# Performance work log

Measured on AMD Instinct MI355X. Metric: run time of the kernel, lower is better.

Reference implementation:

```python
"""Hybrid decoder trunk (DEPTH layers), parallel gated branches, Griffin-style merge.

Inputs:
  x: (BATCH, SEQ, D_MODEL) residual stream
  p: (DEPTH, BATCH, SEQ, PLE_DIM) per-layer input embeddings
  parameters stacked over a leading DEPTH axis (rpe_table and final_norm_g shared).
Each layer: h = RMSNorm(x); one combined input projection of h whose columns are
partitioned among (A) MoBA block-sparse attention q/k/v + SiLU gate path,
(B) sliding-window GQA with sinks q/k/v + SiLU gate path, (C) conv + RG-LRU
input + SiLU gate path, and 3 per-channel sigmoid merge gates. Each branch output
(BRANCH_WIDTH wide) is multiplied by SiLU(gate path), projected to D_MODEL,
weighted by its sigmoid merge gate, summed, passed through one output projection
and added to x. Then x += sigmoid(RMSNorm(x) W_pg) * (p[i] W_pp).
A T5 relative-position bias table (32 buckets x all attention heads) is shared by
all layers and added to the logits of both attention branches.
Output: RMSNorm(x_final), shape (BATCH, SEQ, D_MODEL).
"""
import math
import jax, jax.numpy as jnp
from jax import lax
import numpy as np


D_MODEL = 2048
BATCH = 4
SEQ = 4096
DEPTH = 2

PLE_DIM = 256
N_BRANCH = 3
BRANCH_WIDTH = D_MODEL // 2
A_HEADS = 8
A_HEAD_DIM = BRANCH_WIDTH // A_HEADS
MOBA_BLOCK = 256
MOBA_TOPK = 3
MOBA_CHUNK = 32
B_Q_HEADS = 16
B_KV_HEADS = 4
B_HEAD_DIM = BRANCH_WIDTH // B_Q_HEADS
B_KV_WIDTH = B_KV_HEADS * B_HEAD_DIM
WINDOW = 128
C_BLOCKS = 8
C_BLOCK_DIM = BRANCH_WIDTH // C_BLOCKS
CONV_WIDTH = 4
LRU_C = 8.0
RPE_BUCKETS = 32
RPE_MAX_DIST = 128
RPE_HEADS = A_HEADS + B_Q_HEADS
EPS = 1e-6
NEG = -1e30
IN_SPLIT_SIZES = (BRANCH_WIDTH, BRANCH_WIDTH, BRANCH_WIDTH, BRANCH_WIDTH,
                  BRANCH_WIDTH, B_KV_WIDTH, B_KV_WIDTH, BRANCH_WIDTH,
                  BRANCH_WIDTH, BRANCH_WIDTH,
                  N_BRANCH * D_MODEL)
IN_WIDTH = sum(IN_SPLIT_SIZES)


def rmsnorm(x, g):
    xf = x.astype(jnp.float32)
    y = xf * lax.rsqrt(jnp.mean(xf * xf, axis=-1, keepdims=True) + EPS)
    return (y * g.astype(jnp.float32)).astype(x.dtype)


def t5_bucket(dist):
    n = jnp.maximum(dist, 0)
    max_exact = RPE_BUCKETS // 2
    large = max_exact + (jnp.log(jnp.maximum(n, 1).astype(jnp.float32) / max_exact)
                         / math.log(RPE_MAX_DIST / max_exact)
                         * (RPE_BUCKETS - max_exact)).astype(jnp.int32)
    large = jnp.minimum(large, RPE_BUCKETS - 1)
    return jnp.where(n < max_exact, n, large)


def moba_attention(q, k, v, table):
    bsz, seq, nh, dh = q.shape
    L = MOBA_BLOCK
    nb = -(-seq // L)
    pad = nb * L - seq
    scale = dh ** -0.5
    qh = q.transpose(0, 2, 1, 3)
    kb = jnp.pad(k, ((0, 0), (0, pad), (0, 0), (0, 0))).reshape(bsz, nb, L, nh, dh).transpose(0, 3, 1, 2, 4)
    vb = jnp.pad(v, ((0, 0), (0, pad), (0, 0), (0, 0))).reshape(bsz, nb, L, nh, dh).transpose(0, 3, 1, 2, 4)
    qblk = jnp.arange(seq) // L
    n_sel = min(MOBA_TOPK, nb - 1)
    if n_sel > 0:
        kmean = jnp.mean(kb.astype(jnp.float32), axis=3)
        gate = jnp.einsum('bhsd,bhnd->bhsn', qh.astype(jnp.float32), kmean)
        past = jnp.arange(nb)[None, :] < qblk[:, None]
        gate = jnp.where(past, gate, NEG)
        _, sel = lax.top_k(gate, n_sel)
    bi = jnp.arange(bsz)[:, None, None, None]
    hi = jnp.arange(nh)[None, :, None, None]

    def chunk(c):
        start = c * MOBA_CHUNK
        qc = lax.dynamic_slice_in_dim(qh, start, MOBA_CHUNK, axis=2)
        qpos = start + jnp.arange(MOBA_CHUNK)
        j = start // L
        k_own = lax.dynamic_index_in_dim(kb, j, axis=2, keepdims=False)
        v_own = lax.dynamic_index_in_dim(vb, j, axis=2, keepdims=False)
        dist = qpos[:, None] - (j * L + jnp.arange(L))[None, :]
        s_own = jnp.einsum('bhcd,bhld->bhcl', qc, k_own, preferred_element_type=jnp.float32) * scale
        s_own = s_own + table[:, t5_bucket(dist)].astype(jnp.float32)
        s_own = jnp.where(dist >= 0, s_own, NEG)
        if n_sel == 0:
            p_own = jax.nn.softmax(s_own, axis=-1).astype(v.dtype)
            return jnp.einsum('bhcl,bhld->bhcd', p_own, v_own)
        idx = lax.dynamic_slice_in_dim(sel, start, MOBA_CHUNK, axis=2)
        k_g = kb[bi, hi, idx]
        v_g = vb[bi, hi, idx]
        dist_g = qpos[None, None, :, None, None] - (idx[..., None] * L + jnp.arange(L))
        s_g = jnp.einsum('bhcd,bhcnld->bhcnl', qc, k_g, preferred_element_type=jnp.float32) * scale
        s_g = s_g + table[hi[..., None], t5_bucket(dist_g)].astype(jnp.float32)
        s_g = jnp.where((idx < j)[..., None], s_g, NEG)
        logits = jnp.concatenate([s_g.reshape(bsz, nh, MOBA_CHUNK, n_sel * L), s_own], axis=-1)
        p = jax.nn.softmax(logits, axis=-1).astype(v.dtype)
        p_g = p[..., :n_sel * L].reshape(bsz, nh, MOBA_CHUNK, n_sel, L)
        p_own = p[..., n_sel * L:]
        return (jnp.einsum('bhcnl,bhcnld->bhcd', p_g, v_g)
                + jnp.einsum('bhcl,bhld->bhcd', p_own, v_own))

    out = lax.map(chunk, jnp.arange(seq // MOBA_CHUNK))
    return out.transpose(1, 0, 3, 2, 4).reshape(bsz, seq, nh * dh)


def swa_attention(q, k, v, sinks, table):
    bsz, seq, hq, dh = q.shape
    hkv = k.shape[2]
    grp = hq // hkv
    W = WINDOW
    nb = seq // W
    scale = dh ** -0.5
    qb = q.reshape(bsz, nb, W, hkv, grp, dh)
    kb = k.reshape(bsz, nb, W, hkv, dh)
    vb = v.reshape(bsz, nb, W, hkv, dh)
    kband = jnp.concatenate([jnp.pad(kb, ((0, 0), (1, 0), (0, 0), (0, 0), (0, 0)))[:, :-1], kb], axis=2)
    vband = jnp.concatenate([jnp.pad(vb, ((0, 0), (1, 0), (0, 0), (0, 0), (0, 0)))[:, :-1], vb], axis=2)
    s = jnp.einsum('bnqhgd,bnlhd->bhgnql', qb, kband, preferred_element_type=jnp.float32) * scale
    koff = jnp.arange(2 * W) - W
    dist = jnp.arange(W)[:, None] - koff[None, :]
    bias = table[t5_bucket(dist)].transpose(2, 0, 1).reshape(hkv, grp, 1, W, 2 * W)
    s = s + bias.astype(jnp.float32)
    kpos = jnp.arange(nb)[:, None, None] * W + koff[None, None, :]
    mask = (dist >= 0)[None] & (dist < W)[None] & (kpos >= 0)
    s = jnp.where(mask, s, NEG)
    sink_col = jnp.broadcast_to(sinks.astype(jnp.float32).reshape(1, hkv, grp, 1, 1, 1), s.shape[:-1] + (1,))
    p = jax.nn.softmax(jnp.concatenate([s, sink_col], axis=-1), axis=-1)[..., :-1].astype(v.dtype)
    out = jnp.einsum('bhgnql,bnlhd->bnqhgd', p, vband)
    return out.reshape(bsz, seq, hq * dh)


def rglru_branch(xc, conv_w, conv_b, w_r, b_r, w_i, b_i, lam):
    bsz, seq, ch = xc.shape
    conv = lax.conv_general_dilated(xc, conv_w.reshape(CONV_WIDTH, 1, ch), window_strides=(1,),
                                    padding=[(CONV_WIDTH - 1, 0)], dimension_numbers=('NWC', 'WIO', 'NWC'),
                                    feature_group_count=ch) + conv_b
    xb = conv.reshape(bsz, seq, C_BLOCKS, C_BLOCK_DIM)
    r = jax.nn.sigmoid((jnp.einsum('bsnc,ncd->bsnd', xb, w_r).reshape(bsz, seq, ch) + b_r).astype(jnp.float32))
    i = jax.nn.sigmoid((jnp.einsum('bsnc,ncd->bsnd', xb, w_i).reshape(bsz, seq, ch) + b_i).astype(jnp.float32))
    log_a = -LRU_C * r * jax.nn.softplus(-lam.astype(jnp.float32))
    a = jnp.exp(log_a)
    b = jnp.sqrt(jnp.maximum(-jnp.expm1(2.0 * log_a), 0.0)) * (i * conv.astype(jnp.float32))

    def combine(left, right):
        a1, b1 = left
        a2, b2 = right
        return a1 * a2, a2 * b1 + b2

    _, h = lax.associative_scan(combine, (a, b), axis=1)
    return h.astype(xc.dtype)


def mixer_layer(x, p_i, rpe_table, norm_g, w_in, sinks, conv_w, conv_b, w_r, b_r, w_i, b_i, lam,
                w_br, w_out, ple_norm_g, w_pg, w_pp):
    bsz, seq, _ = x.shape
    h = rmsnorm(x, norm_g)
    proj = h @ w_in
    cuts = [int(c) for c in np.cumsum(IN_SPLIT_SIZES)[:-1]]
    qa, ka, va, ga, qb, kb, vb, gb, xc, gc, mg = jnp.split(proj, cuts, axis=-1)
    ya = moba_attention(qa.reshape(bsz, seq, A_HEADS, A_HEAD_DIM), ka.reshape(bsz, seq, A_HEADS, A_HEAD_DIM),
                        va.reshape(bsz, seq, A_HEADS, A_HEAD_DIM), rpe_table[:, :A_HEADS].T)
    yb = swa_attention(qb.reshape(bsz, seq, B_Q_HEADS, B_HEAD_DIM), kb.reshape(bsz, seq, B_KV_HEADS, B_HEAD_DIM),
                       vb.reshape(bsz, seq, B_KV_HEADS, B_HEAD_DIM), sinks, rpe_table[:, A_HEADS:])
    yc = rglru_branch(xc, conv_w, conv_b, w_r, b_r, w_i, b_i, lam)
    y = jnp.stack([ya * jax.nn.silu(ga), yb * jax.nn.silu(gb), yc * jax.nn.silu(gc)], axis=2)
    y_d = jnp.einsum('bsnc,ncd->bsnd', y, w_br)
    gates = jax.nn.sigmoid(mg.reshape(bsz, seq, N_BRANCH, D_MODEL))
    merged = jnp.einsum('bsnd,bsnd->bsd', gates, y_d)
    x = x + merged @ w_out
    x = x + jax.nn.sigmoid(rmsnorm(x, ple_norm_g) @ w_pg) * (p_i @ w_pp)
    return x


def setup_inputs(seed: int = 0) -> dict:
    key = jax.random.key(seed)
    ks = jax.random.split(key, 20)
    f32 = jnp.float32
    nrm = lambda k, shape, s: jax.random.normal(k, shape, f32) * s
    a8 = jax.random.uniform(ks[12], (DEPTH, BRANCH_WIDTH), f32, 0.9, 0.999)
    a = a8 ** (1.0 / LRU_C)
    lam = jnp.log(a) - jnp.log1p(-a)
    return {
        'x': nrm(ks[0], (BATCH, SEQ, D_MODEL), 1.0),
        'p': nrm(ks[1], (DEPTH, BATCH, SEQ, PLE_DIM), 1.0),
        'rpe_table': nrm(ks[2], (RPE_BUCKETS, RPE_HEADS), 0.1),
        'norm_g': 1.0 + nrm(ks[3], (DEPTH, D_MODEL), 0.02),
        'w_in': nrm(ks[4], (DEPTH, D_MODEL, IN_WIDTH), D_MODEL ** -0.5),
        'sinks': nrm(ks[5], (DEPTH, B_Q_HEADS), 0.5),
        'conv_w': nrm(ks[6], (DEPTH, CONV_WIDTH, BRANCH_WIDTH), CONV_WIDTH ** -0.5),
        'conv_b': nrm(ks[7], (DEPTH, BRANCH_WIDTH), 0.01),
        'w_r': nrm(ks[8], (DEPTH, C_BLOCKS, C_BLOCK_DIM, C_BLOCK_DIM), C_BLOCK_DIM ** -0.5),
        'b_r': nrm(ks[9], (DEPTH, BRANCH_WIDTH), 0.01),
        'w_i': nrm(ks[10], (DEPTH, C_BLOCKS, C_BLOCK_DIM, C_BLOCK_DIM), C_BLOCK_DIM ** -0.5),
        'b_i': nrm(ks[11], (DEPTH, BRANCH_WIDTH), 0.01),
        'lam': lam,
        'w_br': nrm(ks[13], (DEPTH, N_BRANCH, BRANCH_WIDTH, D_MODEL), BRANCH_WIDTH ** -0.5),
        'w_out': nrm(ks[14], (DEPTH, D_MODEL, D_MODEL), D_MODEL ** -0.5),
        'ple_norm_g': 1.0 + nrm(ks[15], (DEPTH, D_MODEL), 0.02),
        'w_pg': nrm(ks[16], (DEPTH, D_MODEL, D_MODEL), D_MODEL ** -0.5),
        'w_pp': nrm(ks[17], (DEPTH, PLE_DIM, D_MODEL), PLE_DIM ** -0.5),
        'final_norm_g': 1.0 + nrm(ks[18], (D_MODEL,), 0.02),
    }


def reference(x, p, rpe_table, norm_g, w_in, sinks, conv_w, conv_b, w_r, b_r, w_i, b_i, lam,
              w_br, w_out, ple_norm_g, w_pg, w_pp, final_norm_g):
    for i in range(DEPTH):
        x = mixer_layer(x, p[i], rpe_table, norm_g[i], w_in[i], sinks[i], conv_w[i], conv_b[i],
                        w_r[i], b_r[i], w_i[i], b_i[i], lam[i], w_br[i], w_out[i],
                        ple_norm_g[i], w_pg[i], w_pp[i])
    return rmsnorm(x, final_norm_g)
```

## Files before the change

kernel.hip:

```cpp
#include <hip/hip_runtime.h>
#include <hip/hip_cooperative_groups.h>
#include <cstdio>
#include <cstdint>
namespace cg = cooperative_groups;

#define LAS __attribute__((address_space(3)))
typedef unsigned short bf16_t;
typedef short bf16x8 __attribute__((ext_vector_type(8)));
typedef float f32x4 __attribute__((ext_vector_type(4)));
typedef float f32x2 __attribute__((ext_vector_type(2)));
typedef float f32x16 __attribute__((ext_vector_type(16)));
typedef unsigned u32x4 __attribute__((ext_vector_type(4)));
typedef unsigned u32x2 __attribute__((ext_vector_type(2)));
typedef __bf16 bf16x2_t __attribute__((ext_vector_type(2)));

constexpr int BATCH = 4, SEQ = 4096, DM = 2048, M = BATCH * SEQ, DEPTH = 2, PLE = 256;
constexpr int NIN = 14848, NA = 8704, NG = 6144;
constexpr int C_QA = 0, C_KA = 1024, C_VA = 2048, C_GA = 3072, C_QB = 4096, C_KB = 5120, C_VB = 5376, C_GB = 5632, C_XC = 6656, C_GC = 7680;
constexpr float EPS = 1e-6f, LOG2E = 1.4426950408889634f, NEGF = -1e30f;

constexpr size_t SZ_WIN = (size_t)DEPTH * NIN * DM * 2, SZ_WBR = (size_t)DEPTH * 3 * DM * 1024 * 2, SZ_WSQ = (size_t)DEPTH * DM * DM * 2;
constexpr size_t SZ_WPP = (size_t)DEPTH * DM * PLE * 2, SZ_WRI = (size_t)DEPTH * 8 * 128 * 128 * 2;
constexpr int N8 = 10752, NB16 = 4096;
constexpr size_t OFF_WIN = 0, OFF_WIN8 = OFF_WIN, OFF_WINB = OFF_WIN8 + (size_t)DEPTH * N8 * DM, OFF_XB8 = OFF_WINB + (size_t)DEPTH * NB16 * DM * 2, OFF_WBR = OFF_WIN + SZ_WIN, OFF_WOUT = OFF_WBR + SZ_WBR, OFF_WPG = OFF_WOUT + SZ_WSQ, OFF_WPP = OFF_WPG + SZ_WSQ;
// ... 483 lines not shown
    }
    }
#undef LRU_LOAD
}

__device__ __forceinline__ void lru_fix_item(const Ptrs& P, int it) {
    const int tid = opq((P.wave << 6) | lane_id()), b = it >> 6, c = it & 63, tg = tid >> 7, c8 = tid & 127;
    f32x4 H0 = {0.f, 0.f, 0.f, 0.f}, H1 = {0.f, 0.f, 0.f, 0.f};
    int cc = 0;
#pragma unroll 1
    for (; cc + 8 <= c; cc += 8) {
        f32x4 a0[8], a1[8], h0[8], h1[8];
#pragma unroll
        for (int u = 0; u < 8; ++u) { const size_t o = (size_t)(b * 64 + cc + u) * 1024 + c8 * 8;
            a0[u] = *(const f32x4*)(P.CHA() + o); a1[u] = *(const f32x4*)(P.CHA() + o + 4); h0[u] = *(const f32x4*)(P.CHH() + o); h1[u] = *(const f32x4*)(P.CHH() + o + 4); }
#pragma unroll
        for (int u = 0; u < 8; ++u) { H0 = a0[u] * H0 + h0[u]; H1 = a1[u] * H1 + h1[u]; }
    }
    for (; cc < c; ++cc) { const size_t o = (size_t)(b * 64 + cc) * 1024 + c8 * 8;
        const f32x4 a0 = *(const f32x4*)(P.CHA() + o), a1 = *(const f32x4*)(P.CHA() + o + 4), h0 = *(const f32x4*)(P.CHH() + o), h1 = *(const f32x4*)(P.CHH() + o + 4);
        H0 = a0 * H0 + h0; H1 = a1 * H1 + h1; }
#pragma unroll 4
    for (int k = 0; k < 16; ++k) { const size_t row = (size_t)(b * SEQ + c * 64 + tg + 4 * k);
        const u32x4 hw = *(const u32x4*)(P.HL() + row * 1024 + c8 * 8), cw = *(const u32x4*)(P.CA() + row * 1024 + c8 * 8), gw = *(const u32x4*)(P.PA() + row * NA + C_GC + c8 * 8);
        u32x4 o;
        o.x = pk2((bf_lo(hw.x) + bf_lo(cw.x) * H0[0]) * bf_lo(gw.x), (bf_hi(hw.x) + bf_hi(cw.x) * H0[1]) * bf_hi(gw.x));
        o.y = pk2((bf_lo(hw.y) + bf_lo(cw.y) * H0[2]) * bf_lo(gw.y), (bf_hi(hw.y) + bf_hi(cw.y) * H0[3]) * bf_hi(gw.y));
        o.z = pk2((bf_lo(hw.z) + bf_lo(cw.z) * H1[0]) * bf_lo(gw.z), (bf_hi(hw.z) + bf_hi(cw.z) * H1[1]) * bf_hi(gw.z));
        o.w = pk2((bf_lo(hw.w) + bf_lo(cw.w) * H1[2]) * bf_lo(gw.w), (bf_hi(hw.w) + bf_hi(cw.w) * H1[3]) * bf_hi(gw.w));
        *(u32x4*)(P.YC() + row * 1024 + c8 * 8) = o; }
}

#define SOFTMAX_TILE(p0, p1, m, l, NO, o, pw) do { \
    float rm_ = fmaxf(p0[0], p1[0]); \
    _Pragma("unroll") for (int r = 1; r < 16; ++r) rm_ = fmaxf(rm_, fmaxf(p0[r], p1[r])); \
    rm_ = fmaxf(rm_, __shfl_xor(rm_, 32)); \
    if (__ballot(rm_ > m + 8.f) != 0ull) {        \
        const float mn_ = fmaxf(m, rm_); const float al_ = __builtin_amdgcn_exp2f(m - mn_); m = mn_; l *= al_; \
        _Pragma("unroll") for (int d_ = 0; d_ < NO; ++d_) o[d_] *= al_; } \
    float ps_ = 0.f; \
    _Pragma("unroll") for (int r = 0; r < 16; ++r) { p0[r] = __builtin_amdgcn_exp2f(p0[r] - m); p1[r] = __builtin_amdgcn_exp2f(p1[r] - m); ps_ += p0[r] + p1[r]; } \
    l += ps_; \
    pw[0] = (u32x4){pk2(p0[0], p0[1]), pk2(p0[2], p0[3]), pk2(p0[4], p0[5]), pk2(p0[6], p0[7])}; \
    pw[1] = (u32x4){pk2(p0[8], p0[9]), pk2(p0[10], p0[11]), pk2(p0[12], p0[13]), pk2(p0[14], p0[15])}; \
    pw[2] = (u32x4){pk2(p1[0], p1[1]), pk2(p1[2], p1[3]), pk2(p1[4], p1[5]), pk2(p1[6], p1[7])}; \
    pw[3] = (u32x4){pk2(p1[8], p1[9]), pk2(p1[10], p1[11]), pk2(p1[12], p1[13]), pk2(p1[14], p1[15])}; } while (0)

__device__ __forceinline__ void moba_load_q(bf16x8 (&qr)[8], const Ptrs& P, size_t qrow, int h, int hi) {
#pragma unroll
    for (int ks = 0; ks < 8; ++ks) qr[ks] = *(const bf16x8*)(P.PA() + qrow * NA + C_QA + h * 128 + ks * 16 + hi * 8);
}
__device__ __forceinline__ void moba_list_item(const Ptrs& P, int bh, int j) {
    const int tid = opq((P.wave << 6) | lane_id()), lane = tid & 63, wid = __builtin_amdgcn_readfirstlane(tid >> 6), r32 = lane & 31, hi = lane >> 5;
    const int b = bh >> 3, h = bh & 7, t = j * 256 + 32 * wid + r32;
    bf16x8 qr[8]; moba_load_q(qr, P, (size_t)(b * SEQ + t), h, hi);
    f32x16 ga = {};
#pragma unroll
    for (int ks = 0; ks < 8; ++ks) { const bf16x8 kf = *(const bf16x8*)(P.KM() + ((size_t)(bh * 16 + (r32 & 15))) * 128 + ks * 16 + hi * 8);
        ga = __builtin_amdgcn_mfma_f32_32x32x16_bf16(kf, qr[ks], ga, 0, 0, 0); }
    float g[16];
#pragma unroll
    for (int e = 0; e < 8; ++e) { const float mine = ga[e], oth = __shfl_xor(mine, 32);
        const float lo = hi ? oth : mine, hh = hi ? mine : oth;
        g[(e & 3) + 8 * (e >> 2)] = lo; g[4 + (e & 3) + 8 * (e >> 2)] = hh; }
    const float NI = -3.0e38f;
    unsigned sel = 0u;
#pragma unroll
    for (int pass = 0; pass < 3; ++pass) { float best = NI; int bi = -1;
#pragma unroll
        for (int n = 0; n < 16; ++n) { const bool ok = (n < j) && (((sel >> n) & 1u) == 0u) && (g[n] > best); best = ok ? g[n] : best; bi = ok ? n : bi; }
        if (bi >= 0) sel |= 1u << bi; }
    for (int n = 0; n < j; ++n) {
        const bool sb = (((sel >> n) & 1u) != 0u) && (hi == 0);
        const unsigned long long mk = __ballot(sb);
        if (mk != 0ull) {
            unsigned base = 0u;
            if (lane == 0) base = atomicAdd(P.SELCNT() + bh * 16 + n, (unsigned)__popcll(mk));
            base = (unsigned)__builtin_amdgcn_readfirstlane((int)base);
            if (sb) { const unsigned pos = base + (unsigned)__popcll(mk & ((1ull << lane) - 1ull)); const unsigned k = (unsigned)__popc(sel & ((1u << n) - 1u));
                if (pos < 4096u) P.LIST()[(size_t)(bh * 16 + n) * 4096 + pos] = (unsigned)t | (k << 12); }
        }
    }
}
__device__ __forceinline__ void moba_kv_item(LAS unsigned char* lds, const Ptrs& P, int bh, int n, int beg, int end) {
    const int tid = opq((P.wave << 6) | lane_id()), lane = tid & 63, wid = __builtin_amdgcn_readfirstlane(tid >> 6), r32 = lane & 31, hi = lane >> 5;
    const int b = bh >> 3, h = bh & 7;
    const float SC = 0.08838834764831845f * LOG2E;
    LAS unsigned char* kb = lds; LAS unsigned char* vb = lds + 69632; LAS float* lut = (LAS float*)(lds + 136192);
    if (tid < 129) lut[tid] = P.rpe[t5_bucket(tid) * 24 + h] * LOG2E;
    const float cbias = P.rpe[31 * 24 + h] * LOG2E;
    {   const int kr = tid >> 4, kc8 = tid & 15, vd = tid >> 5, vk8 = tid & 31;
        u32x4 rg[8], rv[8];
#pragma unroll
        for (int i = 0; i < 8; ++i) rg[i] = *(const u32x4*)(P.PA() + (size_t)(b * SEQ + n * 256 + kr + 32 * i) * NA + C_KA + h * 128 + kc8 * 8);
#pragma unroll
        for (int i = 0; i < 8; ++i) rv[i] = *(const u32x4*)(P.VTA() + ((size_t)(bh * 128 + vd + 16 * i)) * SEQ + n * 256 + vk8 * 8);
#pragma unroll
        for (int i = 0; i < 8; ++i) *(LAS u32x4*)(kb + (kr + 32 * i) * 272 + kc8 * 16) = rg[i];
#pragma unroll
        for (int i = 0; i < 8; ++i) { *(LAS u32x2*)(vb + (vd + 16 * i) * 520 + vk8 * 16) = (u32x2){rv[i].x, rv[i].y}; *(LAS u32x2*)(vb + (vd + 16 * i) * 520 + vk8 * 16 + 8) = (u32x2){rv[i].z, rv[i].w}; }
    }
    __syncthreads();
    const int ntile = (end - beg + 31) >> 5;
    const unsigned* list = P.LIST() + (size_t)(bh * 16 + n) * 4096;
    bf16x8 qn[8]; unsigned en = 0u; bool vn = false;
    if (wid < ntile) { const int idx = beg + wid * 32 + r32; vn = idx < end; en = list[vn ? idx : beg]; moba_load_q(qn, P, (size_t)(b * SEQ + (int)(en & 4095u)), h, hi); }
#pragma unroll 1
    for (int qt = wid; qt < ntile; qt += 8) {
        const bool valid = vn; const unsigned e = en;
        const int t = (int)(e & 4095u), k = (int)(e >> 12);
        bf16x8 qr[8];
#pragma unroll
        for (int ks = 0; ks < 8; ++ks) qr[ks] = qn[ks];
        if (qt + 8 < ntile) { const int idx = beg + (qt + 8) * 32 + r32; vn = idx < end; en = list[vn ? idx : beg]; moba_load_q(qn, P, (size_t)(b * SEQ + (int)(en & 4095u)), h, hi); }
        float m = NEGF, l = 0.f; f32x16 o[4]; o[0] = f32x16{}; o[1] = f32x16{}; o[2] = f32x16{}; o[3] = f32x16{};
        const bool allfar = (__ballot(t < n * 256 + 383) == 0ull);
#pragma unroll 1
        for (int kvt = 0; kvt < 4; ++kvt) {
            f32x16 p0 = {}, p1 = {};
#pragma unroll
            for (int ks = 0; ks < 8; ++ks) { const bf16x8 k0 = *(const LAS bf16x8*)(kb + (kvt * 64 + r32) * 272 + ks * 32 + hi * 16), k1 = *(const LAS bf16x8*)(kb + (kvt * 64 + 32 + r32) * 272 + ks * 32 + hi * 16);
                p0 = __builtin_amdgcn_mfma_f32_32x32x16_bf16(k0, qr[ks], p0, 0, 0, 0); p1 = __builtin_amdgcn_mfma_f32_32x32x16_bf16(k1, qr[ks], p1, 0, 0, 0); }
            if (allfar) {
#pragma unroll
                for (int r = 0; r < 16; ++r) { p0[r] = p0[r] * SC + cbias; p1[r] = p1[r] * SC + cbias; }
            } else {
                const int dbase = t - n * 256 - 64 * kvt;
#pragma unroll
                for (int g4 = 0; g4 < 4; ++g4) {
#pragma unroll
                    for (int e4 = 0; e4 < 4; ++e4) { const int r = 4 * g4 + e4; const int d0 = dbase - crow(r, hi), d1 = d0 - 32;
                        p0[r] = p0[r] * SC + lut[min(max(d0, 0), 128)]; p1[r] = p1[r] * SC + lut[min(max(d1, 0), 128)]; }
                    __builtin_amdgcn_sched_barrier(0);
                }
            }
            u32x4 pw[4];
            SOFTMAX_TILE(p0, p1, m, l, 4, o, pw);
#pragma unroll
            for (int sl = 0; sl < 4; ++sl)
#pragma unroll
                for (int dt = 0; dt < 4; ++dt) { const LAS unsigned char* vp = vb + (dt * 32 + r32) * 520 + (kvt * 64 + 16 * sl + 4 * hi) * 2;
                    const u32x2 lo = *(const LAS u32x2*)vp, hh = *(const LAS u32x2*)(vp + 16);
                    const u32x4 vf = {lo.x, lo.y, hh.x, hh.y};
                    o[dt] = __builtin_amdgcn_mfma_f32_32x32x16_bf16(__builtin_bit_cast(bf16x8, vf), __builtin_bit_cast(bf16x8, pw[sl]), o[dt], 0, 0, 0); }
        }
        const float lt = l + __shfl_xor(l, 32); const float inv = __builtin_amdgcn_rcpf(lt);
        if (valid) {
            const size_t slot = ((size_t)bh * SEQ + t) * 3 + k;
            if (hi == 0) *(f32x2*)(P.ML() + slot * 2) = (f32x2){m, lt};
            bf16_t* po = P.PO() + slot * 128;
#pragma unroll
            for (int dt = 0; dt < 4; ++dt)
#pragma unroll
                for (int g4 = 0; g4 < 4; ++g4) { const int d = 32 * dt + 8 * g4 + 4 * hi;
                    *(u32x2*)(po + d) = (u32x2){pk2(o[dt][4 * g4] * inv, o[dt][4 * g4 + 1] * inv), pk2(o[dt][4 * g4 + 2] * inv, o[dt][4 * g4 + 3] * inv)}; }
        }
    }
    __syncthreads();
}
__device__ __forceinline__ void moba_own_item(LAS unsigned char* lds, const Ptrs& P, int b, int h, int j) {
    const int tid = opq((P.wave << 6) | lane_id()), lane = tid & 63, wid = __builtin_amdgcn_readfirstlane(tid >> 6), r32 = lane & 31, hi = lane >> 5;
    const float SC = 0.08838834764831845f * LOG2E;
    LAS unsigned char* kb = lds; LAS unsigned char* vb = lds + 69632; LAS float* lut = (LAS float*)(lds + 136192);
    if (tid < 129) lut[tid] = P.rpe[t5_bucket(tid) * 24 + h] * LOG2E;
    const int bh = b * 8 + h;
    const int q_local = 32 * wid + r32, t = j * 256 + q_local; const size_t qrow = (size_t)(b * SEQ + t);
    bf16x8 qr[8]; moba_load_q(qr, P, qrow, h, hi);
    {   const int kr = tid >> 4, kc8 = tid & 15, vd = tid >> 5, vk8 = tid & 31;
        u32x4 rg[8], rv[8];
#pragma unroll
        for (int i = 0; i < 8; ++i) rg[i] = *(const u32x4*)(P.PA() + (size_t)(b * SEQ + j * 256 + kr + 32 * i) * NA + C_KA + h * 128 + kc8 * 8);
#pragma unroll
        for (int i = 0; i < 8; ++i) rv[i] = *(const u32x4*)(P.VTA() + ((size_t)(bh * 128 + vd + 16 * i)) * SEQ + j * 256 + vk8 * 8);
#pragma unroll
        for (int i = 0; i < 8; ++i) *(LAS u32x4*)(kb + (kr + 32 * i) * 272 + kc8 * 16) = rg[i];
#pragma unroll
        for (int i = 0; i < 8; ++i) { *(LAS u32x2*)(vb + (vd + 16 * i) * 520 + vk8 * 16) = (u32x2){rv[i].x, rv[i].y}; *(LAS u32x2*)(vb + (vd + 16 * i) * 520 + vk8 * 16 + 8) = (u32x2){rv[i].z, rv[i].w}; }
    }
    const int nsel = j < 3 ? j : 3;
    const size_t slot0 = ((size_t)bh * SEQ + t) * 3;
    float mk[3], lk[3];
#pragma unroll
    for (int k = 0; k < 3; ++k) { mk[k] = NEGF; lk[k] = 0.f;
        if (k < nsel) { const f32x2 v = *(const f32x2*)(P.ML() + (slot0 + k) * 2); mk[k] = v[0]; lk[k] = v[1]; } }
    __syncthreads();
    float m = NEGF, l = 0.f; f32x16 o[4]; o[0] = f32x16{}; o[1] = f32x16{}; o[2] = f32x16{}; o[3] = f32x16{};
    const int ntt = ((32 * wid + 31) >> 6) + 1;
#pragma unroll 1
    for (int tt = 0; tt < ntt; ++tt) {
        f32x16 p0 = {}, p1 = {};
#pragma unroll
        for (int ks = 0; ks < 8; ++ks) { const bf16x8 k0 = *(const LAS bf16x8*)(kb + (tt * 64 + r32) * 272 + ks * 32 + hi * 16), k1 = *(const LAS bf16x8*)(kb + (tt * 64 + 32 + r32) * 272 + ks * 32 + hi * 16);
            p0 = __builtin_amdgcn_mfma_f32_32x32x16_bf16(k0, qr[ks], p0, 0, 0, 0); p1 = __builtin_amdgcn_mfma_f32_32x32x16_bf16(k1, qr[ks], p1, 0, 0, 0); }
        const int dbase = q_local - 64 * tt;
#pragma unroll
        for (int g4 = 0; g4 < 4; ++g4) {
#pragma unroll
            for (int e4 = 0; e4 < 4; ++e4) { const int r = 4 * g4 + e4; const int d0 = dbase - crow(r, hi), d1 = d0 - 32;
                const float b0 = lut[min(max(d0, 0), 128)], b1 = lut[min(max(d1, 0), 128)];
                p0[r] = (d0 >= 0) ? p0[r] * SC + b0 : NEGF; p1[r] = (d1 >= 0) ? p1[r] * SC + b1 : NEGF; }
            __builtin_amdgcn_sched_barrier(0);
        }
        u32x4 pw[4];
        SOFTMAX_TILE(p0, p1, m, l, 4, o, pw);
#pragma unroll
        for (int sl = 0; sl < 4; ++sl)
#pragma unroll
            for (int dt = 0; dt < 4; ++dt) { const LAS unsigned char* vp = vb + (dt * 32 + r32) * 520 + (tt * 64 + 16 * sl + 4 * hi) * 2;
                const u32x2 lo = *(const LAS u32x2*)vp, hh = *(const LAS u32x2*)(vp + 16);
                const u32x4 vf = {lo.x, lo.y, hh.x, hh.y};
                o[dt] = __builtin_amdgcn_mfma_f32_32x32x16_bf16(__builtin_bit_cast(bf16x8, vf), __builtin_bit_cast(bf16x8, pw[sl]), o[dt], 0, 0, 0); }
    }
    float lown = l + __shfl_xor(l, 32);
    float Mx = m;
#pragma unroll
    for (int k = 0; k < 3; ++k) if (k < nsel) Mx = fmaxf(Mx, mk[k]);
    const float wo = __builtin_amdgcn_exp2f(m - Mx); float L = lown * wo;
#pragma unroll
    for (int dt = 0; dt < 4; ++dt) o[dt] *= wo;
#pragma unroll
    for (int k = 0; k < 3; ++k) if (k < nsel) { const float wk = lk[k] * __builtin_amdgcn_exp2f(mk[k] - Mx); L += wk;
        const bf16_t* po = P.PO() + (slot0 + k) * 128;
#pragma unroll
        for (int dt = 0; dt < 4; ++dt)
#pragma unroll
            for (int g4 = 0; g4 < 4; ++g4) { const u32x2 w = *(const u32x2*)(po + 32 * dt + 8 * g4 + 4 * hi);
                o[dt][4 * g4] += wk * bf_lo(w.x); o[dt][4 * g4 + 1] += wk * bf_hi(w.x); o[dt][4 * g4 + 2] += wk * bf_lo(w.y); o[dt][4 * g4 + 3] += wk * bf_hi(w.y); } }
    const float inv = __builtin_amdgcn_rcpf(L);
#pragma unroll
    for (int dt = 0; dt < 4; ++dt)
#pragma unroll
        for (int g4 = 0; g4 < 4; ++g4) { const int d = 32 * dt + 8 * g4 + 4 * hi;
            const u32x2 gw = *(const u32x2*)(P.PA() + qrow * NA + C_GA + h * 128 + d);
            const float i64 = inv * 16.f; int w8 = 0;
            w8 = __builtin_amdgcn_cvt_pk_fp8_f32(o[dt][4 * g4] * i64 * bf_lo(gw.x), o[dt][4 * g4 + 1] * i64 * bf_hi(gw.x), w8, false); w8 = __builtin_amdgcn_cvt_pk_fp8_f32(o[dt][4 * g4 + 2] * i64 * bf_lo(gw.y), o[dt][4 * g4 + 3] * i64 * bf_hi(gw.y), w8, true);
            *(unsigned*)(P.Y8() + qrow * 2048 + h * 128 + d) = (unsigned)w8; }
    __syncthreads();
}
__device__ const unsigned char MOBA_SCHED[8][3] = {{0 + 32, 9, 255}, {0 + 16 + 32, 10, 13}, {4, 11, 12}, {1 + 32, 8, 14}, {1 + 16 + 32, 7, 255}, {5, 3 + 32, 255}, {2 + 32, 6, 255}, {2 + 16 + 32, 3 + 16 + 32, 255}};

__device__ __forceinline__ void swa_item(LAS unsigned char* lds, const Ptrs& P, int l, int b, int hk, int qblk) {
    const int tid = opq((P.wave << 6) | lane_id()), lane = tid & 63, wid = __builtin_amdgcn_readfirstlane(tid >> 6), r32 = lane & 31, hi = lane >> 5;
    const float SC = 0.125f * LOG2E;
    LAS unsigned char* kb = lds; LAS unsigned char* vb = lds + 36864; LAS float* lut = (LAS float*)(lds + 70144);
    const int kvbase = qblk * 128 - 128;
#pragma unroll
    for (int i = 0; i < 4; ++i) { const int r = (tid >> 3) + 64 * i, c8 = tid & 7, kv = kvbase + r;
        u32x4 w = {0u, 0u, 0u, 0u};
        if (kv >= 0) w = *(const u32x4*)(P.PA() + (size_t)(b * SEQ + kv) * NA + C_KB + hk * 64 + c8 * 8);
        *(LAS u32x4*)(kb + r * 144 + c8 * 16) = w; }
#pragma unroll
    for (int i = 0; i < 4; ++i) { const int d = (tid >> 5) + 16 * i, k8 = tid & 31, kv = kvbase + k8 * 8;
        u32x4 w = {0u, 0u, 0u, 0u};
        if (kv >= 0) w = *(const u32x4*)(P.VTB() + ((size_t)((b * 4 + hk) * 64 + d)) * SEQ + kv);
        *(LAS u32x2*)(vb + d * 520 + k8 * 16) = (u32x2){w.x, w.y}; *(LAS u32x2*)(vb + d * 520 + k8 * 16 + 8) = (u32x2){w.z, w.w}; }
    { const int g = tid >> 7, dist = tid & 127; lut[tid] = P.rpe[t5_bucket(dist) * 24 + 8 + hk * 4 + g] * LOG2E; }
    const int g = wid >> 1, hq = hk * 4 + g;
    const float sink2 = P.sinks[l * 16 + hq] * LOG2E;
    bf16x8 qrs[2][4];
#pragma unroll
    for (int qs = 0; qs < 2; ++qs)
#pragma unroll
        for (int ks = 0; ks < 4; ++ks) qrs[qs][ks] = *(const bf16x8*)(P.PA() + (size_t)(b * SEQ + qblk * 128 + 32 * (2 * (wid & 1) + qs) + r32) * NA + C_QB + hq * 64 + ks * 16 + hi * 8);
    __syncthreads();
#pragma unroll
    for (int qs = 0; qs < 2; ++qs) {
        const int qq = 2 * (wid & 1) + qs, q_local = 32 * qq + r32; const size_t qrow = (size_t)(b * SEQ + qblk * 128 + q_local);
        bf16x8 qr[4];
#pragma unroll
        for (int ks = 0; ks < 4; ++ks) qr[ks] = qrs[qs][ks];
        float m = NEGF, lsum = 0.f; f32x16 o[2]; o[0] = f32x16{}; o[1] = f32x16{};
        const int tk_hi = (32 * qq + 159) >> 6, tk_lo = (32 * qq + 1) >> 6;
#pragma unroll 1
        for (int tk = tk_hi; tk >= tk_lo; --tk) {
            f32x16 p0 = {}, p1 = {};
#pragma unroll
            for (int ks = 0; ks < 4; ++ks) { const bf16x8 k0 = *(const LAS bf16x8*)(kb + (tk * 64 + r32) * 144 + ks * 32 + hi * 16), k1 = *(const LAS bf16x8*)(kb + (tk * 64 + 32 + r32) * 144 + ks * 32 + hi * 16);
                p0 = __builtin_amdgcn_mfma_f32_32x32x16_bf16(k0, qr[ks], p0, 0, 0, 0); p1 = __builtin_amdgcn_mfma_f32_32x32x16_bf16(k1, qr[ks], p1, 0, 0, 0); }
            const int dbase = 128 + q_local - tk * 64;
#pragma unroll
            for (int r = 0; r < 16; ++r) { const int d0 = dbase - crow(r, hi), d1 = d0 - 32;
                const int rb0 = tk * 64 + crow(r, hi), rb1 = rb0 + 32;
                const bool v0 = (d0 >= 0) && (d0 < 128) && (qblk > 0 || rb0 >= 128), v1 = (d1 >= 0) && (d1 < 128) && (qblk > 0 || rb1 >= 128);
                const float b0 = lut[g * 128 + (d0 & 127)], b1 = lut[g * 128 + (d1 & 127)];
                p0[r] = v0 ? p0[r] * SC + b0 : NEGF; p1[r] = v1 ? p1[r] * SC + b1 : NEGF; }
            u32x4 pw[4];
            SOFTMAX_TILE(p0, p1, m, lsum, 2, o, pw);
#pragma unroll
            for (int dt = 0; dt < 2; ++dt)
#pragma unroll
                for (int s = 0; s < 4; ++s) { const LAS unsigned char* vp = vb + (dt * 32 + r32) * 520 + (tk * 64 + 16 * s + 4 * hi) * 2;
                    const u32x2 lo = *(const LAS u32x2*)vp, hh = *(const LAS u32x2*)(vp + 16);
                    const u32x4 vf = {lo.x, lo.y, hh.x, hh.y};
                    o[dt] = __builtin_amdgcn_mfma_f32_32x32x16_bf16(__builtin_bit_cast(bf16x8, vf), __builtin_bit_cast(bf16x8, pw[s]), o[dt], 0, 0, 0); }
        }
        const float lt = lsum + __shfl_xor(lsum, 32) + __builtin_amdgcn_exp2f(sink2 - m); const float inv = __builtin_amdgcn_rcpf(lt);
#pragma unroll
        for (int dt = 0; dt < 2; ++dt)
#pragma unroll
            for (int g4 = 0; g4 < 4; ++g4) { const int d = 32 * dt + 8 * g4 + 4 * hi;
                const u32x2 gw = *(const u32x2*)(P.PA() + qrow * NA + C_GB + hq * 64 + d);
                const float i64 = inv * 16.f; int w8 = 0;
                w8 = __builtin_amdgcn_cvt_pk_fp8_f32(o[dt][4 * g4] * i64 * bf_lo(gw.x), o[dt][4 * g4 + 1] * i64 * bf_hi(gw.x), w8, false); w8 = __builtin_amdgcn_cvt_pk_fp8_f32(o[dt][4 * g4 + 2] * i64 * bf_lo(gw.y), o[dt][4 * g4 + 3] * i64 * bf_hi(gw.y), w8, true);
                *(unsigned*)(P.Y8() + qrow * 2048 + 1024 + hq * 64 + d) = (unsigned)w8; }
    }
    __syncthreads();
}

#define XB_TMO      128
#define XB_XCNT(j)  (256  + 64 * (j))
#define XB_XSUB(j)  (1280 + 64 * (j))
#define XB_XGEN(j)  (2304 + 64 * (j))
#define XB_TOP      3328
#define XB_TOPGEN   3392
#define XCD_BAR_WORDS 3456
#define XB_SPIN_CAP (1u << 18)

__device__ __forceinline__ unsigned xb_ld(unsigned* p)              { return __hip_atomic_load(p, __ATOMIC_RELAXED, __HIP_MEMORY_SCOPE_AGENT); }
__device__ __forceinline__ unsigned xb_add(unsigned* p, unsigned v) { return __hip_atomic_fetch_add(p, v, __ATOMIC_RELAXED, __HIP_MEMORY_SCOPE_AGENT); }
__device__ __forceinline__ unsigned xb_xcc_id() { return (unsigned)__builtin_amdgcn_s_getreg((3 << 11) | 20) & 0xFu; }
#define XB_SPIN(cond, bar) do { unsigned _sp = 0; while (cond) { __builtin_amdgcn_s_sleep(1); \
    if ((++_sp & 255u) == 0u) { if (xb_ld(&(bar)[XB_TMO])) break; if (_sp > XB_SPIN_CAP) { atomicAdd(&(bar)[XB_TMO], 1u); break; } } } } while (0)

struct XcdBarrier {
    unsigned* bar; unsigned x; int wave;
    volatile LAS unsigned* st;
};

__device__ __forceinline__ XcdBarrier xcd_barrier_post(unsigned* bar, volatile LAS unsigned* st, int wave) {
    XcdBarrier b; b.bar = bar; b.x = xb_xcc_id(); b.st = st; b.wave = wave;
    if (wave == 0 && lane_id() == 0) (void)xb_add(&bar[XB_XCNT(b.x)], 1u);
    return b;
}
__device__ __forceinline__ void xcd_barrier_complete(unsigned* bar, unsigned x, unsigned& nloc, unsigned& nx) {
    const unsigned G = gridDim.x * gridDim.y * gridDim.z;
    unsigned sum, cnt, mine, sp = 0u;
    for (;;) {
        sum = 0u; cnt = 0u; mine = 0u;
#pragma unroll
        for (unsigned j = 0; j < 16; ++j) { const unsigned c = xb_ld(&bar[XB_XCNT(j)]); sum += c; cnt += (c > 0u) ? 1u : 0u; mine = (j == x) ? c : mine; }
        if (sum == G) break;
        __builtin_amdgcn_s_sleep(1);
        if ((++sp & 255u) == 0u) { if (xb_ld(&bar[XB_TMO])) break; if (sp > XB_SPIN_CAP) { atomicAdd(&bar[XB_TMO], 1u); break; } }
    }
    nloc = mine > 0u ? mine : 1u; nx = cnt > 0u ? cnt : 1u;
}

__device__ __forceinline__ void xcd_barrier(const XcdBarrier& b) {
    asm volatile("s_waitcnt vmcnt(0)" ::: "memory");
    __syncthreads();
    if (b.wave == 0 && lane_id() == 0) {
        unsigned* bar = launder_s(b.bar);
        __builtin_amdgcn_s_waitcnt(0);
        unsigned nloc = b.st[0], nx = b.st[1];
        if (nloc == 0u) { xcd_barrier_complete(bar, b.x, nloc, nx); b.st[0] = nloc; b.st[1] = nx; }
        const unsigned old = xb_add(&bar[XB_XSUB(b.x)], 1u);
        const unsigned gen = old / nloc;
        if (old + 1u == (gen + 1u) * nloc) {
            __builtin_amdgcn_fence(__ATOMIC_RELEASE, "agent");
            asm volatile("s_waitcnt vmcnt(0)" ::: "memory");
            const unsigned og = xb_add(&bar[XB_TOP], 1u);
            const unsigned tg = og / nx;
            if (og + 1u == (tg + 1u) * nx) xb_add(&bar[XB_TOPGEN], 1u);
            else XB_SPIN(xb_ld(&bar[XB_TOPGEN]) == tg, bar);
            __builtin_amdgcn_fence(__ATOMIC_ACQUIRE, "agent");
            xb_add(&bar[XB_XGEN(b.x)], 1u);
            asm volatile("s_waitcnt vmcnt(0)" ::: "memory");
        } else {
            XB_SPIN(xb_ld(&bar[XB_XGEN(b.x)]) == gen, bar);
            __builtin_amdgcn_fence(__ATOMIC_ACQUIRE, "agent");
            asm volatile("s_waitcnt vmcnt(0)" ::: "memory");
        }
    }
    __syncthreads();
}

template <int l> __device__ __forceinline__ void layer_phases(LAS unsigned char* lds, Ptrs& P, const XcdBarrier& xbar, KArgs kargs, const int lo, const int hi, const int lane0, const int wave, const int G0, const int bx0) {
#define PHASE_BEGIN() P.reload(launder_s(kargs)); const int G = sopq(G0), bx = sopq(bx0); const int lane = opq(lane_id()); const int gw = bx * 8 + wave, NGW = G * 8; (void)gw; (void)NGW; (void)lane
#define IN(k) (lo <= (k) && (k) < hi)
#define SEAM(k) do { if (IN(k) && IN((k) + 1)) xcd_barrier(xbar); } while (0)
        constexpr int pb = 1 + 8 * l;
        if (IN(pb)) {
            PHASE_BEGIN();
#ifndef NO_P1
            { pg8::Gemm g{(const bf16_t*)P.XB8(), (const bf16_t*)(P.WIN8() + (size_t)l * N8 * DM), DM / 2, DM / 2, DM / 2, 0, 0, P.wave}; pg8::StaticOrder S; S.init(M, N8, G, bx);
              pg8::EpiIn E{P.PA(), P.GT(), P.SSQ() + (size_t)(2 * l) * M, 1, 1.f / 512.f};
              pg8::gemm_phase<pg8::EpiIn, pg8::StaticOrder, true, true>(lds, g, S, E); }
            { pg8::Gemm g{P.XB(), P.WINB() + (size_t)l * NB16 * DM, DM, DM, DM, 0, 0, P.wave}; pg8::StaticOrder S; S.init(M, NB16, G, bx);
              pg8::EpiIn E{P.PA(), P.GT(), P.SSQ() + (size_t)(2 * l) * M, 2, 1.f};
              pg8::gemm_phase<pg8::EpiIn, pg8::StaticOrder, true, false>(lds, g, S, E); }
#endif
        }
        SEAM(pb);
        if (IN(pb + 1)) {
            PHASE_BEGIN();
#ifndef NO_P2A
#ifndef REP_P2A
#define REP_P2A 1
#endif
            for (int rep = 0; rep < REP_P2A; ++rep) {
            if (bx == 0) { const int t_ = (P.wave << 6) | lane_id(); P.SELCNT()[t_] = 0u; if (t_ < 32) P.SELCNT()[512 + t_] = 0u; }
#ifndef REP_KM
#define REP_KM 1
#endif
#ifndef REP_VT
#define REP_VT 1
#endif
#ifndef REP_LRU
#define REP_LRU 1
#endif
            for (int r2 = 0; r2 < REP_KM; ++r2)
            for (int it = bx; it < BATCH * 8 * 16; it += G) kmean_item(lds, P, it);
            for (int r2 = 0; r2 < REP_VT; ++r2)
            for (int it = gw; it < 5120; it += NGW) vtrans_item(lds + wave * 9216, P, it, lane);
            __syncthreads();
            for (int r2 = 0; r2 < REP_LRU; ++r2)
            lru_local_phase(lds, P, l, bx, G);
            __syncthreads(); }
#endif
        }
        SEAM(pb + 1);
        if (IN(pb + 2)) {
            PHASE_BEGIN();
            for (int it = bx; it < 512; it += G) { const int j = it & 15; if (j > 0) moba_list_item(P, it >> 4, j); }
            for (int it = bx; it < 256; it += G) lru_fix_item(P, it);
            for (int it = bx; it < 512; it += G) swa_item(lds, P, l, it >> 7, (it >> 5) & 3, it & 31);
        }
        SEAM(pb + 2);
        if (IN(pb + 3)) {
            PHASE_BEGIN();
#ifndef REP_KV
#define REP_KV 1
#endif
            for (int it = bx; it < 256; it += G) { const int bh = it >> 3;
                int pre[16]; pre[0] = 0;
#pragma unroll
                for (int n = 0; n < 15; ++n) { int c = (int)P.SELCNT()[bh * 16 + n]; c = c < 4096 ? c : 4096; pre[n + 1] = pre[n] + ((c + 511) >> 9); }
                const int total = __builtin_amdgcn_readfirstlane(pre[15]);
                volatile LAS int* qw = (volatile LAS int*)(lds + LDS_BYTES - 128);
                for (;;) {
                    if (P.wave == 0 && lane_id() == 0) qw[0] = (int)atomicAdd(P.SELCNT() + 512 + bh, 1u);
                    __syncthreads();
                    const int u = __builtin_amdgcn_readfirstlane(qw[0]);
                    __syncthreads();
                    if (u >= total) break;
                    int n = 0;
#pragma unroll
                    for (int k = 1; k < 15; ++k) n += (u >= pre[k]) ? 1 : 0;
                    int pn_ = 0;
#pragma unroll
                    for (int k = 0; k < 15; ++k) pn_ = (k == n) ? pre[k] : pn_;
                    int cnt = (int)P.SELCNT()[bh * 16 + n]; cnt = cnt < 4096 ? cnt : 4096; cnt = __builtin_amdgcn_readfirstlane(cnt);
                    const int beg = (u - pn_) << 9, end = (beg + 512 < cnt) ? beg + 512 : cnt;
                    moba_kv_item(lds, P, bh, n, beg, end);
                } }
        }
        SEAM(pb + 3);
        if (IN(pb + 4)) {
            PHASE_BEGIN();
#ifndef REP_OWN
#define REP_OWN 1
#endif
            for (int rep = 0; rep < REP_OWN; ++rep)
            for (int it = bx; it < 256; it += G) { const int bh = it >> 3, sb = it & 7;
                moba_own_item(lds, P, bh >> 3, bh & 7, 15 - sb);
                moba_own_item(lds, P, bh >> 3, bh & 7, sb); }
        }
        SEAM(pb + 4);
        if (IN(pb + 5)) {
            PHASE_BEGIN();
#ifndef NO_P3
            { pg8::Gemm g{(const bf16_t*)P.Y8(), (const bf16_t*)(P.WBR8() + (size_t)l * 2 * DM * 1024), 1024, 512, 512, (size_t)1024, (size_t)DM * 1024, P.wave}; pg8::ZOrder2 S; S.S.init(M, DM, G, bx);
              pg8::EpiMerge E{P.GT(), P.MG(), 1.f / 512.f};
              pg8::gemm_phase<pg8::EpiMerge, pg8::ZOrder2, true, true>(lds, g, S, E); }
            { pg8::Gemm g{P.YC(), P.WBR() + (size_t)(l * 3 + 2) * DM * 1024, 1024, 1024, 1024, 0, 0, P.wave}; pg8::ZFixed S; S.S.init(M, DM, G, bx); S.z = 2;
              pg8::EpiMerge E{P.GT(), P.MG(), 1.f};
              pg8::gemm_phase<pg8::EpiMerge, pg8::ZFixed, true, false>(lds, g, S, E); }
#endif
        }
        SEAM(pb + 5);
        if (IN(pb + 6)) {
            PHASE_BEGIN();
            { pg8::Gemm g{P.MG(), P.WOUT() + (size_t)l * DM * DM, DM, DM, DM, 0, 0, P.wave}; pg8::StaticOrder S; S.init(M, DM, G, bx);
              pg8::EpiOut E{l == 0 ? P.x : P.out, P.X1(), P.XB1(), P.SSQ() + (size_t)(1 + 2 * l) * M};
#ifndef NO_P4
              pg8::gemm_phase<pg8::EpiOut, pg8::StaticOrder, true>(lds, g, S, E);
#endif
            }
            { pg8::Gemm g{P.PB() + (size_t)l * M * PLE, P.WPP() + (size_t)l * DM * PLE, PLE, PLE, PLE, 0, 0, P.wave}; pg8::StaticOrder S; S.init(M, DM, G, bx);
              pg8::EpiPlain E{P.T(), DM};
#ifndef NO_P4T
              pg8::gemm_phase<pg8::EpiPlain, pg8::StaticOrder, true>(lds, g, S, E);
#endif
            }
        }
        SEAM(pb + 6);
        if (IN(pb + 7)) {
            PHASE_BEGIN();
            pg8::Gemm g{P.XB1(), P.WPG() + (size_t)l * DM * DM, DM, DM, DM, 0, 0, P.wave}; pg8::StaticOrder S; S.init(M, DM, G, bx);
            pg8::EpiPle E{P.X1(), P.T(), P.SSQ() + (size_t)(1 + 2 * l) * M, P.out, P.XB(), P.XB8(), P.SSQ() + (size_t)(2 + 2 * l) * M, l + 1 < DEPTH};
#ifndef NO_P5
            pg8::gemm_phase<pg8::EpiPle, pg8::StaticOrder, true>(lds, g, S, E);
#endif
        }
        SEAM(pb + 7);

#undef IN
#undef SEAM
#undef PHASE_BEGIN
}

constexpr int NPH = 18;

__global__ void __launch_bounds__(NTHR, 2) fwd_kernel(Args args) {
    extern __shared__ __attribute__((aligned(16))) unsigned char lds_raw[];
    LAS unsigned char* lds = (LAS unsigned char*)lds_raw;
    cg::grid_group grid = cg::this_grid();
    const int tid = threadIdx.x, lane0 = tid & 63, wave = __builtin_amdgcn_readfirstlane(tid >> 6);
    const int G0 = gridDim.x, bx0 = blockIdx.x;
#define PHASE_BEGIN() P.reload(launder_s(kargs)); const int G = sopq(G0), bx = sopq(bx0); const int lane = opq(lane_id()); const int gw = bx * 8 + wave, NGW = G * 8; (void)gw; (void)NGW; (void)lane
    unsigned char* ws = args.ws;
    Ptrs P;
    KArgs kargs = (KArgs)__builtin_amdgcn_kernarg_segment_ptr();
    P.wave = wave;
    const int lo = args.ph_lo, hi = args.ph_hi;
    volatile LAS unsigned* bst = (volatile LAS unsigned*)(lds + LDS_BYTES - 64);
    if (tid < 2) bst[tid] = 0u;
    __syncthreads();
    const XcdBarrier xbar = xcd_barrier_post((unsigned*)(ws + OFF_BAR), bst, wave);
    if (hi > 1000) grid.sync();
#define IN(k) (lo <= (k) && (k) < hi)
#define SEAM(k) do { if (IN(k) && IN((k) + 1)) xcd_barrier(xbar); } while (0)

#ifndef REP_P0
#define REP_P0 1
#endif
    if (IN(0)) for (int rep0 = 0; rep0 < REP_P0; ++rep0) {
        PHASE_BEGIN();
// ... 69 lines not shown
```

Baseline: 3.513 ms.

## Replace dynamic MoBA KV work queue with static schedule and add MFMA priority hints

The atomic-counter work queue that split each (batch,head,block) selection list into 512-row chunks is replaced by a static MOBA_SCHED table. Each workgroup now processes up to three block items, optionally split in half, with the bounds computed inside moba_kv_item. The intent is to remove the atomics and the extra barriers per work unit. s_setprio(1) is also wrapped around the MFMA loops in the three attention kernels so waves issuing matrix work get scheduling priority. The risk is load imbalance, since the static schedule assumes roughly uniform selection counts, while the dynamic queue balanced uneven counts.

```diff
diff --git a/kernel.hip b/kernel.hip
--- a/kernel.hip
+++ b/kernel.hip
@@ -589,7 +589,7 @@
         }
     }
 }
-__device__ __forceinline__ void moba_kv_item(LAS unsigned char* lds, const Ptrs& P, int bh, int n, int beg, int end) {
+__device__ __forceinline__ void moba_kv_item(LAS unsigned char* lds, const Ptrs& P, int bh, int n, int part, bool split) {
     const int tid = opq((P.wave << 6) | lane_id()), lane = tid & 63, wid = __builtin_amdgcn_readfirstlane(tid >> 6), r32 = lane & 31, hi = lane >> 5;
     const int b = bh >> 3, h = bh & 7;
     const float SC = 0.08838834764831845f * LOG2E;
@@ -607,6 +607,9 @@
 #pragma unroll
         for (int i = 0; i < 8; ++i) { *(LAS u32x2*)(vb + (vd + 16 * i) * 520 + vk8 * 16) = (u32x2){rv[i].x, rv[i].y}; *(LAS u32x2*)(vb + (vd + 16 * i) * 520 + vk8 * 16 + 8) = (u32x2){rv[i].z, rv[i].w}; }
     }
+    int cnt = (int)P.SELCNT()[bh * 16 + n]; cnt = cnt < 4096 ? cnt : 4096; cnt = __builtin_amdgcn_readfirstlane(cnt);
+    int beg = 0, end = cnt;
+    if (split) { int half = ((cnt >> 1) + 31) & ~31; half = half < cnt ? half : cnt; if (part == 0) end = half; else beg = half; }
     __syncthreads();
     const int ntile = (end - beg + 31) >> 5;
     const unsigned* list = P.LIST() + (size_t)(bh * 16 + n) * 4096;
@@ -625,9 +628,11 @@
 #pragma unroll 1
         for (int kvt = 0; kvt < 4; ++kvt) {
             f32x16 p0 = {}, p1 = {};
+__builtin_amdgcn_s_setprio(1);
 #pragma unroll
             for (int ks = 0; ks < 8; ++ks) { const bf16x8 k0 = *(const LAS bf16x8*)(kb + (kvt * 64 + r32) * 272 + ks * 32 + hi * 16), k1 = *(const LAS bf16x8*)(kb + (kvt * 64 + 32 + r32) * 272 + ks * 32 + hi * 16);
                 p0 = __builtin_amdgcn_mfma_f32_32x32x16_bf16(k0, qr[ks], p0, 0, 0, 0); p1 = __builtin_amdgcn_mfma_f32_32x32x16_bf16(k1, qr[ks], p1, 0, 0, 0); }
+__builtin_amdgcn_s_setprio(0);
             if (allfar) {
 #pragma unroll
                 for (int r = 0; r < 16; ++r) { p0[r] = p0[r] * SC + cbias; p1[r] = p1[r] * SC + cbias; }
@@ -643,6 +648,7 @@
             }
             u32x4 pw[4];
             SOFTMAX_TILE(p0, p1, m, l, 4, o, pw);
+__builtin_amdgcn_s_setprio(1);
 #pragma unroll
             for (int sl = 0; sl < 4; ++sl)
 #pragma unroll
@@ -650,6 +656,7 @@
                     const u32x2 lo = *(const LAS u32x2*)vp, hh = *(const LAS u32x2*)(vp + 16);
                     const u32x4 vf = {lo.x, lo.y, hh.x, hh.y};
                     o[dt] = __builtin_amdgcn_mfma_f32_32x32x16_bf16(__builtin_bit_cast(bf16x8, vf), __builtin_bit_cast(bf16x8, pw[sl]), o[dt], 0, 0, 0); }
+__builtin_amdgcn_s_setprio(0);
         }
         const float lt = l + __shfl_xor(l, 32); const float inv = __builtin_amdgcn_rcpf(lt);
         if (valid) {
@@ -696,9 +703,11 @@
 #pragma unroll 1
     for (int tt = 0; tt < ntt; ++tt) {
         f32x16 p0 = {}, p1 = {};
+__builtin_amdgcn_s_setprio(1);
 #pragma unroll
         for (int ks = 0; ks < 8; ++ks) { const bf16x8 k0 = *(const LAS bf16x8*)(kb + (tt * 64 + r32) * 272 + ks * 32 + hi * 16), k1 = *(const LAS bf16x8*)(kb + (tt * 64 + 32 + r32) * 272 + ks * 32 + hi * 16);
             p0 = __builtin_amdgcn_mfma_f32_32x32x16_bf16(k0, qr[ks], p0, 0, 0, 0); p1 = __builtin_amdgcn_mfma_f32_32x32x16_bf16(k1, qr[ks], p1, 0, 0, 0); }
+__builtin_amdgcn_s_setprio(0);
         const int dbase = q_local - 64 * tt;
 #pragma unroll
         for (int g4 = 0; g4 < 4; ++g4) {
@@ -710,6 +719,7 @@
         }
         u32x4 pw[4];
         SOFTMAX_TILE(p0, p1, m, l, 4, o, pw);
+__builtin_amdgcn_s_setprio(1);
 #pragma unroll
         for (int sl = 0; sl < 4; ++sl)
 #pragma unroll
@@ -717,6 +727,7 @@
                 const u32x2 lo = *(const LAS u32x2*)vp, hh = *(const LAS u32x2*)(vp + 16);
                 const u32x4 vf = {lo.x, lo.y, hh.x, hh.y};
                 o[dt] = __builtin_amdgcn_mfma_f32_32x32x16_bf16(__builtin_bit_cast(bf16x8, vf), __builtin_bit_cast(bf16x8, pw[sl]), o[dt], 0, 0, 0); }
+__builtin_amdgcn_s_setprio(0);
     }
     float lown = l + __shfl_xor(l, 32);
     float Mx = m;
@@ -781,9 +792,11 @@
 #pragma unroll 1
         for (int tk = tk_hi; tk >= tk_lo; --tk) {
             f32x16 p0 = {}, p1 = {};
+__builtin_amdgcn_s_setprio(1);
 #pragma unroll
             for (int ks = 0; ks < 4; ++ks) { const bf16x8 k0 = *(const LAS bf16x8*)(kb + (tk * 64 + r32) * 144 + ks * 32 + hi * 16), k1 = *(const LAS bf16x8*)(kb + (tk * 64 + 32 + r32) * 144 + ks * 32 + hi * 16);
                 p0 = __builtin_amdgcn_mfma_f32_32x32x16_bf16(k0, qr[ks], p0, 0, 0, 0); p1 = __builtin_amdgcn_mfma_f32_32x32x16_bf16(k1, qr[ks], p1, 0, 0, 0); }
+__builtin_amdgcn_s_setprio(0);
             const int dbase = 128 + q_local - tk * 64;
 #pragma unroll
             for (int r = 0; r < 16; ++r) { const int d0 = dbase - crow(r, hi), d1 = d0 - 32;
@@ -793,6 +806,7 @@
                 p0[r] = v0 ? p0[r] * SC + b0 : NEGF; p1[r] = v1 ? p1[r] * SC + b1 : NEGF; }
             u32x4 pw[4];
             SOFTMAX_TILE(p0, p1, m, lsum, 2, o, pw);
+__builtin_amdgcn_s_setprio(1);
 #pragma unroll
             for (int dt = 0; dt < 2; ++dt)
 #pragma unroll
@@ -800,6 +814,7 @@
                     const u32x2 lo = *(const LAS u32x2*)vp, hh = *(const LAS u32x2*)(vp + 16);
                     const u32x4 vf = {lo.x, lo.y, hh.x, hh.y};
                     o[dt] = __builtin_amdgcn_mfma_f32_32x32x16_bf16(__builtin_bit_cast(bf16x8, vf), __builtin_bit_cast(bf16x8, pw[s]), o[dt], 0, 0, 0); }
+__builtin_amdgcn_s_setprio(0);
         }
         const float lt = lsum + __shfl_xor(lsum, 32) + __builtin_amdgcn_exp2f(sink2 - m); const float inv = __builtin_amdgcn_rcpf(lt);
 #pragma unroll
@@ -906,7 +921,7 @@
 #define REP_P2A 1
 #endif
             for (int rep = 0; rep < REP_P2A; ++rep) {
-            if (bx == 0) { const int t_ = (P.wave << 6) | lane_id(); P.SELCNT()[t_] = 0u; if (t_ < 32) P.SELCNT()[512 + t_] = 0u; }
+            if (bx == 0) P.SELCNT()[(P.wave << 6) | lane_id()] = 0u;
 #ifndef REP_KM
 #define REP_KM 1
 #endif
@@ -939,28 +954,10 @@
 #ifndef REP_KV
 #define REP_KV 1
 #endif
-            for (int it = bx; it < 256; it += G) { const int bh = it >> 3;
-                int pre[16]; pre[0] = 0;
-#pragma unroll
-                for (int n = 0; n < 15; ++n) { int c = (int)P.SELCNT()[bh * 16 + n]; c = c < 4096 ? c : 4096; pre[n + 1] = pre[n] + ((c + 511) >> 9); }
-                const int total = __builtin_amdgcn_readfirstlane(pre[15]);
-                volatile LAS int* qw = (volatile LAS int*)(lds + LDS_BYTES - 128);
-                for (;;) {
-                    if (P.wave == 0 && lane_id() == 0) qw[0] = (int)atomicAdd(P.SELCNT() + 512 + bh, 1u);
-                    __syncthreads();
-                    const int u = __builtin_amdgcn_readfirstlane(qw[0]);
-                    __syncthreads();
-                    if (u >= total) break;
-                    int n = 0;
-#pragma unroll
-                    for (int k = 1; k < 15; ++k) n += (u >= pre[k]) ? 1 : 0;
-                    int pn_ = 0;
-#pragma unroll
-                    for (int k = 0; k < 15; ++k) pn_ = (k == n) ? pre[k] : pn_;
-                    int cnt = (int)P.SELCNT()[bh * 16 + n]; cnt = cnt < 4096 ? cnt : 4096; cnt = __builtin_amdgcn_readfirstlane(cnt);
-                    const int beg = (u - pn_) << 9, end = (beg + 512 < cnt) ? beg + 512 : cnt;
-                    moba_kv_item(lds, P, bh, n, beg, end);
-                } }
+            for (int rep = 0; rep < REP_KV; ++rep)
+            for (int it = bx; it < 256; it += G) { const int bh = it >> 3, sb = it & 7;
+#pragma unroll 1
+                for (int q = 0; q < 3; ++q) { const int code = MOBA_SCHED[sb][q]; if (code != 255) moba_kv_item(lds, P, bh, code & 15, (code >> 4) & 1, (code & 32) != 0); } }
         }
         SEAM(pb + 3);
         if (IN(pb + 4)) {
```

After: 3.485 ms. Within noise of the previous version (-0.8%).
